# Kernel tuning notes

Hardware: AMD Instinct MI355X
Metric: run time of the kernel (lower is better)

Reference implementation:

```python
"""Hybrid chunk-causal streaming-encoder block (Hymba-style parallel head groups).

One trunk layer (DEPTH = 1), over all SEQ positions at once:
  mod  = SiLU(c) @ W_ada + b_ada -> adaLN (shift, scale, gate) for the mixer and the FFN sub-layer
  h    = RMSNorm(x) * (1 + scale) + shift
  P    = h @ W_in  (single combined input projection; columns partitioned as
         [conv B | conv C | conv h | MLA q-latent | MLA kv-latent | MLA rotary key])
  conv group : B * causal_depthwise_conv3(C * h_conv)           (D_MODEL/2 channels, 8 groups)
  MLA group  : multi-head latent attention, low-rank q and kv, decoupled rotary key,
               block-causal chunk mask (CHUNK = 64), swept in 128-query blocks
  x    = x + gate * W_out(concat(groupRMS(conv), groupRMS(MLA)))
  h2   = RMSNorm(x) * (1 + scale2) + shift2
  x    = x + gate2 * PEER(h2)   (product-key retrieval over 128^2 single-neuron experts)
  y    = RMSNorm(x)

Inputs: x (BATCH, SEQ, D_MODEL) f32, c (BATCH, D_MODEL) f32, per-layer weights with leading DEPTH axis.
Output: (BATCH, SEQ, D_MODEL).
"""
import jax, jax.numpy as jnp
from jax import lax
import numpy as np

D_MODEL = 2048
BATCH = 4
SEQ = 2048
DEPTH = 1

CHUNK = 64
Q_BLOCK = 128
D_CONV = D_MODEL // 2
CONV_GROUPS = 8
CONV_K = 3
QK_NOPE = 128
QK_ROPE = 64
V_HEAD = 128
MLA_HEADS = (D_MODEL // 2) // V_HEAD
D_ATTN_OUT = MLA_HEADS * V_HEAD
Q_LORA = D_MODEL // 4
KV_LORA = D_MODEL // 4
ROPE_THETA = 10000.0
D_MIX = D_CONV + D_ATTN_OUT
IN_SPLIT_SIZES = (D_CONV, D_CONV, D_CONV, Q_LORA, KV_LORA, QK_ROPE)
IN_COLS = sum(IN_SPLIT_SIZES)
PEER_HEADS = 8
PEER_N_KEYS = 128
PEER_N_EXPERTS = PEER_N_KEYS * PEER_N_KEYS
PEER_QDIM = 256
PEER_TOPK = 16
PEER_TOKEN_BLOCK = 128
N_MOD = 6
EPS = 1e-6
NEG_INF = -1e30


def rms_norm(x, g):
    x32 = x.astype(jnp.float32)
    y = x32 * lax.rsqrt(jnp.mean(x32 * x32, axis=-1, keepdims=True) + EPS)
    return (y * g.astype(jnp.float32)).astype(x.dtype)


def group_rms_norm(x, g, n_groups):
    shp = x.shape
    xg = x.reshape(shp[:-1] + (n_groups, shp[-1] // n_groups)).astype(jnp.float32)
    y = xg * lax.rsqrt(jnp.mean(xg * xg, axis=-1, keepdims=True) + EPS)
    return (y.reshape(shp) * g.astype(jnp.float32)).astype(x.dtype)


def rope_tables(seq, dim):
    inv = 1.0 / (ROPE_THETA ** (jnp.arange(0, dim, 2, dtype=jnp.float32) / dim))
    ang = jnp.arange(seq, dtype=jnp.float32)[:, None] * inv[None, :]
    return jnp.cos(ang), jnp.sin(ang)


def apply_rope(x, cos, sin):
    x32 = x.astype(jnp.float32)
    x1, x2 = jnp.split(x32, 2, axis=-1)
    out = jnp.concatenate([x1 * cos - x2 * sin, x2 * cos + x1 * sin], axis=-1)
    return out.astype(x.dtype)


def short_conv_mixer(b_gate, c_gate, h, conv_w):
    z = c_gate * h
    seq = z.shape[1]
    zp = jnp.pad(z, ((0, 0), (CONV_K - 1, 0), (0, 0)))
    y = conv_w[0] * zp[:, 0:seq]
    for k in range(1, CONV_K):
        y = y + conv_w[k] * zp[:, k:k + seq]
    return b_gate * y


def mla_attention(q_lat, kv_lat, k_rope_raw, g_q_lat, w_uq, g_kv_lat, w_ukv):
    bsz, seq, _ = q_lat.shape
    q = (rms_norm(q_lat, g_q_lat) @ w_uq).reshape(bsz, seq, MLA_HEADS, QK_NOPE + QK_ROPE)
    q_nope, q_rope = q[..., :QK_NOPE], q[..., QK_NOPE:]
    kv = (rms_norm(kv_lat, g_kv_lat) @ w_ukv).reshape(bsz, seq, MLA_HEADS, QK_NOPE + V_HEAD)
    k_nope, v = kv[..., :QK_NOPE], kv[..., QK_NOPE:]
    cos, sin = rope_tables(seq, QK_ROPE)
    q_rope = apply_rope(q_rope, cos[None, :, None, :], sin[None, :, None, :])
    k_rope = apply_rope(k_rope_raw, cos[None], sin[None])
    scale = (QK_NOPE + QK_ROPE) ** -0.5
    chunk_id = jnp.arange(seq) // CHUNK
    outs = []
    for blk in range(seq // Q_BLOCK):
        q0, q1 = blk * Q_BLOCK, (blk + 1) * Q_BLOCK
        s = (jnp.einsum('bqhd,bkhd->bhqk', q_nope[:, q0:q1], k_nope[:, :q1])
             + jnp.einsum('bqhr,bkr->bhqk', q_rope[:, q0:q1], k_rope[:, :q1])).astype(jnp.float32) * scale
        mask = chunk_id[None, :q1] <= chunk_id[q0:q1, None]
        s = jnp.where(mask, s, NEG_INF)
        p = jax.nn.softmax(s, axis=-1).astype(v.dtype)
        outs.append(jnp.einsum('bhqk,bkhd->bqhd', p, v[:, :q1]))
    o = jnp.concatenate(outs, axis=1)
    return o.reshape(bsz, seq, D_ATTN_OUT)


def peer_ffn(h, w_q, sub_keys, u_tab, v_tab):
    bsz, seq, d = h.shape
    q = (h @ w_q).reshape(bsz, seq, PEER_HEADS, 2, PEER_QDIM // 2)
    scores = jnp.einsum('bshpd,hpnd->bshpn', q, sub_keys).astype(jnp.float32)
    top_v, top_i = lax.top_k(scores, PEER_TOPK)
    cand = top_v[..., 0, :, None] + top_v[..., 1, None, :]
    cand = cand.reshape(bsz, seq, PEER_HEADS, PEER_TOPK * PEER_TOPK)
    best_v, best_i = lax.top_k(cand, PEER_TOPK)
    i1 = jnp.take_along_axis(top_i[..., 0, :], best_i // PEER_TOPK, axis=-1)
    i2 = jnp.take_along_axis(top_i[..., 1, :], best_i % PEER_TOPK, axis=-1)
    expert = i1 * PEER_N_KEYS + i2
    gate = jax.nn.softmax(best_v, axis=-1).astype(h.dtype)
    n_sel = PEER_HEADS * PEER_TOPK
    n_blk = (bsz * seq) // PEER_TOKEN_BLOCK
    hb = h.reshape(n_blk, PEER_TOKEN_BLOCK, d)
    eb = expert.reshape(n_blk, PEER_TOKEN_BLOCK, n_sel)
    gb = gate.reshape(n_blk, PEER_TOKEN_BLOCK, n_sel)

    def token_block(args):
        hx, ids, g = args
        u = u_tab[ids]
        a = jnp.einsum('td,tnd->tn', hx, u)
        act = jax.nn.gelu(a, approximate=False) * g
        return jnp.einsum('tn,tnd->td', act, v_tab[ids])

    out = lax.map(token_block, (hb, eb, gb))
    return out.reshape(bsz, seq, d)


def setup_inputs(seed: int = 0) -> dict:
    key = jax.random.key(seed)
    ks = jax.random.split(key, 20)
    f32 = jnp.float32
    nrm = lambda k, shape, s: jax.random.normal(k, shape, f32) * s
    gain = lambda k, shape: 1.0 + 0.02 * jax.random.normal(k, shape, f32)
    L = DEPTH
    return {
        'x': jax.random.normal(ks[0], (BATCH, SEQ, D_MODEL), f32),
        'c': jax.random.normal(ks[1], (BATCH, D_MODEL), f32),
        'w_ada': nrm(ks[2], (L, D_MODEL, N_MOD * D_MODEL), 0.5 * D_MODEL ** -0.5),
        'b_ada': nrm(ks[3], (L, N_MOD * D_MODEL), 0.02),
        'g_norm_mix': gain(ks[4], (L, D_MODEL)),
        'w_in': nrm(ks[5], (L, D_MODEL, IN_COLS), D_MODEL ** -0.5),
        'conv_w': nrm(ks[6], (L, CONV_K, D_CONV), CONV_K ** -0.5),
        'g_q_lat': gain(ks[7], (L, Q_LORA)),
        'w_uq': nrm(ks[8], (L, Q_LORA, MLA_HEADS * (QK_NOPE + QK_ROPE)), Q_LORA ** -0.5),
        'g_kv_lat': gain(ks[9], (L, KV_LORA)),
        'w_ukv': nrm(ks[10], (L, KV_LORA, MLA_HEADS * (QK_NOPE + V_HEAD)), KV_LORA ** -0.5),
        'g_out_conv': gain(ks[11], (L, D_CONV)),
        'g_out_attn': gain(ks[12], (L, D_ATTN_OUT)),
        'w_out': nrm(ks[13], (L, D_MIX, D_MODEL), D_MIX ** -0.5),
        'g_norm_ffn': gain(ks[14], (L, D_MODEL)),
        'peer_w_q': nrm(ks[15], (L, D_MODEL, PEER_HEADS * PEER_QDIM), D_MODEL ** -0.5),
        'peer_sub_keys': nrm(ks[16], (L, PEER_HEADS, 2, PEER_N_KEYS, PEER_QDIM // 2), (PEER_QDIM // 2) ** -0.5),
        'peer_u': nrm(ks[17], (L, PEER_N_EXPERTS, D_MODEL), D_MODEL ** -0.5),
        'peer_v': nrm(ks[18], (L, PEER_N_EXPERTS, D_MODEL), PEER_HEADS ** -0.5),
        'g_final': gain(ks[19], (D_MODEL,)),
    }


def reference(x, c, w_ada, b_ada, g_norm_mix, w_in, conv_w, g_q_lat, w_uq, g_kv_lat, w_ukv,
              g_out_conv, g_out_attn, w_out, g_norm_ffn, peer_w_q, peer_sub_keys, peer_u, peer_v, g_final):
    split_at = np.cumsum(IN_SPLIT_SIZES)[:-1].tolist()
    c_act = jax.nn.silu(c)
    for l in range(DEPTH):
        mod = c_act @ w_ada[l] + b_ada[l]
        sh_m, sc_m, gt_m, sh_f, sc_f, gt_f = [m[:, None, :] for m in jnp.split(mod, N_MOD, axis=-1)]
        h = rms_norm(x, g_norm_mix[l]) * (1 + sc_m) + sh_m
        proj = h @ w_in[l]
        b_g, c_g, h_c, q_lat, kv_lat, k_rope_raw = jnp.split(proj, split_at, axis=-1)
        conv_out = short_conv_mixer(b_g, c_g, h_c, conv_w[l])
        attn_out = mla_attention(q_lat, kv_lat, k_rope_raw, g_q_lat[l], w_uq[l],
                                 g_kv_lat[l], w_ukv[l])
        merged = jnp.concatenate([group_rms_norm(conv_out, g_out_conv[l], CONV_GROUPS),
                                  group_rms_norm(attn_out, g_out_attn[l], MLA_HEADS)], axis=-1)
        x = x + gt_m * (merged @ w_out[l])
        h2 = rms_norm(x, g_norm_ffn[l]) * (1 + sc_f) + sh_f
        x = x + gt_f * peer_ffn(h2, peer_w_q[l], peer_sub_keys[l], peer_u[l], peer_v[l])
    return rms_norm(x, g_final)
```

## Files before the change

### kernel.hip

```cpp
#include <hip/hip_runtime.h>
#include <cstdio>
#include <cstdint>

#ifndef N_LAUNCH_PER_PHASE
#define N_LAUNCH_PER_PHASE 0
#endif

#define DI __device__ __forceinline__
typedef unsigned short u16;
typedef __attribute__((ext_vector_type(8))) short bf16x8;
typedef __attribute__((ext_vector_type(16))) float f32x16;
typedef __attribute__((ext_vector_type(2))) __bf16 bf2_t;
typedef __attribute__((ext_vector_type(2))) float f2_t;
typedef __attribute__((ext_vector_type(4))) unsigned u32x4;
typedef __attribute__((ext_vector_type(2))) unsigned u32x2;
typedef __attribute__((ext_vector_type(4))) float f32x4v;
DI float4 nt_load4(const float* p) { const f32x4v t = __builtin_nontemporal_load((const f32x4v*)p); return make_float4(t[0], t[1], t[2], t[3]); }
DI void nt_store4(void* p, unsigned a, unsigned b, unsigned c, unsigned d) { const u32x4 t = {a, b, c, d}; __builtin_nontemporal_store(t, (u32x4*)p); }
#define MFMA(a, b, c) __builtin_amdgcn_mfma_f32_32x32x16_bf16((a), (b), (c), 0, 0, 0)

constexpr int T_ = 8192, D_ = 2048, S_ = 2048;
constexpr int INC = 4160;
constexpr float EPS = 1e-6f;
constexpr int NPH = 13;
// ... 526 lines not shown
  norm_rows<false, false>(p.in[0], p.in[4], lm, 0, (u16*)(p.ws + WS_H), nullptr, nullptr, row0, 4, row0 + rpb);
}

constexpr int CTR_TILE = 3520, CTR_CHUNK = 3584;
DI int grab(unsigned* ctr, char* smem) {
  __syncthreads();
  if (threadIdx.x == 0) *(volatile unsigned*)(smem + 8) = atomicAdd(ctr, 1u);
  __syncthreads();
  return (int)*(volatile unsigned*)(smem + 8);
}
DI void uv_chunk(const Params& p, int c) {
#pragma unroll 1
  for (int i = 0; i < 4; ++i) {
    const int item = c * 4 + i;
    if (item < 4096) i8_rows_item(p.in[17], (unsigned char*)(p.ws + WS_U), (float*)(p.ws + WS_USC), item);
    else fp8_rows_item(p.in[18], (unsigned char*)(p.ws + WS_V), (float*)(p.ws + WS_VSC), item - 4096);
  }
}
DI void phase2(const Params& p, char* smem, int rep) {
  const u16* H = (const u16*)(p.ws + WS_H); const u16* W = (const u16*)(p.ws + WS_WINT); u16* P = (u16*)(p.ws + WS_P); float* SSQ = (float*)(p.ws + WS_SSQ);
  (void)rep;
  for (int it = blockIdx.x; it < 64 * 32; it += gridDim.x) {
    const int tn = it / 64, tm = it % 64;
    gemm_tile<true>(H, D_, W, D_, D_, tm * 128, tn * 128, smem, [&](f32x16 (&acc)[2][2], int mb, int nb, int r, int hi) __attribute__((always_inline)) {
#pragma unroll
      for (int mi = 0; mi < 2; ++mi)
#pragma unroll
        for (int ni = 0; ni < 2; ++ni)
#pragma unroll
          for (int g = 0; g < 4; ++g) {
            const int row = mb + mi * 32 + r, col = nb + ni * 32 + hi * 4 + 8 * g;
            *(uint2*)(P + (size_t)row * INC + col) = make_uint2(pk2(acc[mi][ni][4 * g], acc[mi][ni][4 * g + 1]), pk2(acc[mi][ni][4 * g + 2], acc[mi][ni][4 * g + 3]));
          }
      if (nb >= 3072) {
#pragma unroll
        for (int mi = 0; mi < 2; ++mi) {
          float ss = 0.f;
#pragma unroll
          for (int ni = 0; ni < 2; ++ni)
#pragma unroll
            for (int i = 0; i < 16; ++i) ss += acc[mi][ni][i] * acc[mi][ni][i];
          ss += __shfl_xor(ss, 32);
          if (hi == 0) SSQ[(size_t)(mb + mi * 32 + r) * 16 + ((nb - 3072) >> 6)] = ss;
        }
      }
    });
  }
}

DI void phase3(const Params& p, char* smem) {
  const u16* P = (const u16*)(p.ws + WS_P);
  u16* Q = (u16*)(p.ws + WS_Q); u16* Kb = (u16*)(p.ws + WS_K); u16* VT = (u16*)(p.ws + WS_VT); u16* MG = (u16*)(p.ws + WS_MG);
  const float2* rope = (const float2*)(p.ws + WS_ROPE); const float* SSQ = (const float*)(p.ws + WS_SSQ);
  float* rs = (float*)(smem + 16 + 2 * 2 * 128 * 72 * 2);
  constexpr int NQ = 64 * 12, NKV = 64 * 16, NKR = 1024, NCV = 1024;
  const float qscale = 0.07216878364870322f * 1.4426950408889634f;
  const int G = (int)gridDim.x, bid = (int)blockIdx.x;
  if (bid < 64) {
    for (int tm = bid; tm < 64; tm += 64) {
      gemm_tile<true>((const u16*)(p.ws + WS_H), D_, (const u16*)(p.ws + WS_WINT), D_, D_, tm * 128, 4096, smem, [&](f32x16 (&acc)[2][2], int mb, int nb, int r, int hi) __attribute__((always_inline)) {
        if (nb != 4096) return;
#pragma unroll
        for (int mi = 0; mi < 2; ++mi) {
          const int row = mb + mi * 32 + r, pos = row & (S_ - 1);
#pragma unroll
          for (int g = 0; g < 4; ++g) {
            const int j = hi * 4 + 8 * g;
            float a0[4], a1[4];
#pragma unroll
            for (int e = 0; e < 4; ++e) {
              const float2 cs = rope[pos * 32 + j + e];
              const float x1 = acc[mi][0][4 * g + e], x2 = acc[mi][1][4 * g + e];
              a0[e] = x1 * cs.x - x2 * cs.y; a1[e] = x2 * cs.x + x1 * cs.y;
            }
            const uint2 lo = make_uint2(pk2(a0[0], a0[1]), pk2(a0[2], a0[3])), hi2 = make_uint2(pk2(a1[0], a1[1]), pk2(a1[2], a1[3]));
#pragma unroll
            for (int h = 0; h < 8; ++h) { *(uint2*)(Kb + (size_t)row * 1536 + h * 192 + 128 + j) = lo; *(uint2*)(Kb + (size_t)row * 1536 + h * 192 + 160 + j) = hi2; }
          }
        }
      });
    }
  }
  const int t_begin = bid < 64 ? NQ + NKV : bid - 64, t_step = G - 64;
  for (int itx = 0; itx < 2; ++itx)
  for (int it = (itx == 0 ? t_begin : NQ + NKV + NKR + bid); it < (itx == 0 ? NQ + NKV : NQ + NKV + NKR + NCV); it += (itx == 0 ? t_step : G)) {
    if (it < NQ) {
      const int tn = it / 64, tm = it % 64;
      __syncthreads();
      if (threadIdx.x < 128) { const float4* sp = (const float4*)(SSQ + (size_t)(tm * 128 + threadIdx.x) * 16); const float4 a = sp[0], b = sp[1]; rs[threadIdx.x] = rsqrtf((((a.x + a.y) + (a.z + a.w)) + ((b.x + b.y) + (b.z + b.w))) * (1.f / 512.f) + EPS); }
      gemm_tile<true>(P + 3072, INC, (const u16*)(p.ws + WS_WUQT), 512, 512, tm * 128, tn * 128, smem, [&](f32x16 (&acc)[2][2], int mb, int nb, int r, int hi) __attribute__((always_inline)) {
        const bool is_rope = ((nb >> 6) % 3) == 2;
#pragma unroll
        for (int mi = 0; mi < 2; ++mi) {
          const int row = mb + mi * 32 + r;
          const float sc = rs[row - tm * 128] * qscale;
          const int pos = row & (S_ - 1);
#pragma unroll
          for (int g = 0; g < 4; ++g) {
            const int j = hi * 4 + 8 * g;
            float a0[4], a1[4];
#pragma unroll
            for (int e = 0; e < 4; ++e) { a0[e] = acc[mi][0][4 * g + e] * sc; a1[e] = acc[mi][1][4 * g + e] * sc; }
            if (is_rope) {
#pragma unroll
              for (int e = 0; e < 4; ++e) {
                const float2 cs = rope[pos * 32 + j + e];
                const float x1 = a0[e], x2 = a1[e];
                a0[e] = x1 * cs.x - x2 * cs.y; a1[e] = x2 * cs.x + x1 * cs.y;
              }
            }
            *(uint2*)(Q + (size_t)row * 1536 + nb + j) = make_uint2(pk2(a0[0], a0[1]), pk2(a0[2], a0[3]));
            *(uint2*)(Q + (size_t)row * 1536 + nb + 32 + j) = make_uint2(pk2(a1[0], a1[1]), pk2(a1[2], a1[3]));
          }
        }
      });
    } else if (it < NQ + NKV) {
      const int j2 = it - NQ, tn = j2 / 64, tm = j2 % 64;
      __syncthreads();
      if (threadIdx.x < 128) { const float4* sp = (const float4*)(SSQ + (size_t)(tm * 128 + threadIdx.x) * 16 + 8); const float4 a = sp[0], b = sp[1]; rs[threadIdx.x] = rsqrtf((((a.x + a.y) + (a.z + a.w)) + ((b.x + b.y) + (b.z + b.w))) * (1.f / 512.f) + EPS); }
      const int head = tn >> 1;
      if ((tn & 1) == 0) {
        gemm_tile<true>(P + 3584, INC, (const u16*)(p.ws + WS_WUKVT), 512, 512, tm * 128, tn * 128, smem, [&](f32x16 (&acc)[2][2], int mb, int nb, int r, int hi) __attribute__((always_inline)) {
#pragma unroll
          for (int mi = 0; mi < 2; ++mi) {
            const int row = mb + mi * 32 + r;
            const float sc = rs[row - tm * 128];
#pragma unroll
            for (int ni = 0; ni < 2; ++ni)
#pragma unroll
              for (int g = 0; g < 4; ++g) {
                const int d = (nb & 127) + ni * 32 + hi * 4 + 8 * g;
                *(uint2*)(Kb + (size_t)row * 1536 + head * 192 + d) = make_uint2(pk2(acc[mi][ni][4 * g] * sc, acc[mi][ni][4 * g + 1] * sc), pk2(acc[mi][ni][4 * g + 2] * sc, acc[mi][ni][4 * g + 3] * sc));
              }
          }
        });
      } else {
        gemm_tile<false>(P + 3584, INC, (const u16*)(p.ws + WS_WUKVT), 512, 512, tm * 128, tn * 128, smem, [&](f32x16 (&acc)[2][2], int mb, int nb, int r, int hi) __attribute__((always_inline)) {
#pragma unroll
          for (int mi = 0; mi < 2; ++mi)
#pragma unroll
            for (int g = 0; g < 4; ++g) {
              const int row0 = mb + mi * 32 + hi * 4 + 8 * g;
              const float s0 = rs[row0 - tm * 128], s1 = rs[row0 + 1 - tm * 128], s2 = rs[row0 + 2 - tm * 128], s3 = rs[row0 + 3 - tm * 128];
              const int b = row0 >> 11, t = row0 & (S_ - 1);
#pragma unroll
              for (int ni = 0; ni < 2; ++ni) {
                const int d = (nb & 127) + ni * 32 + r;
                *(uint2*)(VT + ((size_t)((b * 8 + head) * 128 + d)) * S_ + t) = make_uint2(pk2(acc[mi][ni][4 * g] * s0, acc[mi][ni][4 * g + 1] * s1), pk2(acc[mi][ni][4 * g + 2] * s2, acc[mi][ni][4 * g + 3] * s3));
              }
            }
        });
      }
    } else if (it < NQ + NKV + NKR) {
      const int j2 = it - NQ - NKV;
      const int row = j2 * 8 + (threadIdx.x >> 5), j = threadIdx.x & 31, pos = row & (S_ - 1);
      const float x1 = bflo((unsigned)P[(size_t)row * INC + 4096 + j]), x2 = bflo((unsigned)P[(size_t)row * INC + 4096 + 32 + j]);
      const float2 cs = rope[pos * 32 + j];
      const float o1 = x1 * cs.x - x2 * cs.y, o2 = x2 * cs.x + x1 * cs.y;
      const u16 b1 = (u16)(pk2(o1, 0.f) & 0xffffu), b2 = (u16)(pk2(o2, 0.f) & 0xffffu);
#pragma unroll
      for (int h = 0; h < 8; ++h) { Kb[(size_t)row * 1536 + h * 192 + 128 + j] = b1; Kb[(size_t)row * 1536 + h * 192 + 160 + j] = b2; }
    } else {
      const int j2 = it - NQ - NKV - NKR;
      const int wi = j2 * 4 + (threadIdx.x >> 6), lane = threadIdx.x & 63;
      const int g = wi & 7, run = wi >> 3;
      const int row0 = run * 16, t0 = row0 & (S_ - 1);
      const int ch = g * 128 + lane * 2;
      const float* cw = p.in[6];
      const float w00 = cw[ch], w01 = cw[ch + 1], w10 = cw[1024 + ch], w11 = cw[1024 + ch + 1], w20 = cw[2048 + ch], w21 = cw[2048 + ch + 1];
      float zm1a = 0.f, zm1b = 0.f, zm2a = 0.f, zm2b = 0.f;
      if (t0 > 0) {
        const unsigned c1 = *(const unsigned*)(P + (size_t)(row0 - 1) * INC + 1024 + ch), h1 = *(const unsigned*)(P + (size_t)(row0 - 1) * INC + 2048 + ch);
        const unsigned c2 = *(const unsigned*)(P + (size_t)(row0 - 2) * INC + 1024 + ch), h2 = *(const unsigned*)(P + (size_t)(row0 - 2) * INC + 2048 + ch);
        zm1a = bflo(c1) * bflo(h1); zm1b = bfhi(c1) * bfhi(h1); zm2a = bflo(c2) * bflo(h2); zm2b = bfhi(c2) * bfhi(h2);
      }
#pragma unroll 4
      for (int tt = 0; tt < 16; ++tt) {
        const size_t ro = (size_t)(row0 + tt) * INC;
        const unsigned bb = *(const unsigned*)(P + ro + ch), cc = *(const unsigned*)(P + ro + 1024 + ch), hh = *(const unsigned*)(P + ro + 2048 + ch);
        const float za = bflo(cc) * bflo(hh), zb = bfhi(cc) * bfhi(hh);
        const float ya = bflo(bb) * (w00 * zm2a + w10 * zm1a + w20 * za), yb = bfhi(bb) * (w01 * zm2b + w11 * zm1b + w21 * zb);
        zm2a = zm1a; zm2b = zm1b; zm1a = za; zm1b = zb;
        const float ss = wave_sum(ya * ya + yb * yb);
        const float rstd = rsqrtf(ss * (1.f / 128.f) + EPS);
        *(unsigned*)(MG + (size_t)(row0 + tt) * D_ + ch) = pk2(ya * rstd, yb * rstd);
      }
    }
  }
}

DI void phase4(const Params& p, char* smem) {
  const u16* Q = (const u16*)(p.ws + WS_Q); const u16* Kb = (const u16*)(p.ws + WS_K); const u16* VT = (const u16*)(p.ws + WS_VT);
  u16* MG = (u16*)(p.ws + WS_MG);
  u16* Ks = (u16*)(smem + 16);
  u16* Vs = Ks + 64 * 200;
  float* mrg = (float*)(smem + 16);
  const int tid = threadIdx.x, lane = tid & 63, w = tid >> 6, qh = w & 1, kh = w >> 1, r = lane & 31, hi = lane >> 5;
  for (int it = blockIdx.x; it < 512; it += gridDim.x) {
    const int xq = it & 7, jq = it >> 3, bh = xq + 8 * (jq >> 4);
    const int pi = jq & 15, h = bh & 7, b = bh >> 3;
    for (int sub = 0; sub < 2; ++sub) {
      const int c = sub ? (31 - pi) : pi;
      const size_t qrow = (size_t)b * S_ + c * 64 + qh * 32 + r;
      bf16x8 qf[12];
#pragma unroll
      for (int ks = 0; ks < 12; ++ks) qf[ks] = *(const bf16x8*)(Q + qrow * 1536 + h * 192 + ks * 16 + hi * 8);
      f32x16 O[4];
#pragma unroll
      for (int dt = 0; dt < 4; ++dt)
#pragma unroll
        for (int i = 0; i < 16; ++i) O[dt][i] = 0.f;
      float m = -1e30f, l = 0.f;
      u32x4 kr[6]; u32x4 vr[4];
      const u16* kg = Kb + ((size_t)b * S_ + (tid >> 2)) * 1536 + h * 192 + (tid & 3) * 8;
      const u16* vg = VT + ((size_t)((b * 8 + h) * 128 + (tid >> 1))) * S_ + (tid & 1) * 8;
      u16* ksw = Ks + (tid >> 2) * 200 + (tid & 3) * 8;
      u16* vsw = Vs + (tid >> 1) * 68 + (tid & 1) * 8;
      auto load_tile = [&]() __attribute__((always_inline)) {
#pragma unroll
        for (int i = 0; i < 6; ++i) kr[i] = *(const u32x4*)(kg + i * 32);
#pragma unroll
        for (int i = 0; i < 4; ++i) vr[i] = *(const u32x4*)(vg + i * 16);
        kg += 64 * 1536; vg += 64;
      };
      load_tile();
      for (int kt = 0; kt <= c; ++kt) {
        __syncthreads();
#pragma unroll
        for (int i = 0; i < 6; ++i) *(u32x4*)(ksw + i * 32) = kr[i];
#pragma unroll
        for (int i = 0; i < 4; ++i) { u32x2 lo2 = {vr[i][0], vr[i][1]}, hi2 = {vr[i][2], vr[i][3]}; *(u32x2*)(vsw + i * 16) = lo2; *(u32x2*)(vsw + i * 16 + 4) = hi2; }
        __syncthreads();
        if (kt < c) load_tile();
        f32x16 s;
#pragma unroll
        for (int i = 0; i < 16; ++i) s[i] = 0.f;
        const u16* kp = Ks + (kh * 32 + r) * 200 + hi * 8;
        {
          bf16x8 kf[4];
#pragma unroll
          for (int i = 0; i < 4; ++i) kf[i] = *(const bf16x8*)(kp + i * 16);
#pragma unroll
          for (int ks = 0; ks < 12; ++ks) {
            __builtin_amdgcn_sched_barrier(0);
            s = MFMA(kf[ks & 3], qf[ks], s);
            if (ks + 4 < 12) kf[ks & 3] = *(const bf16x8*)(kp + (ks + 4) * 16);
          }
          __builtin_amdgcn_sched_barrier(0);
        }
        bf16x8 vf0[4];
#pragma unroll
        for (int dt = 0; dt < 4; ++dt) {
          const u16* vp = Vs + (dt * 32 + r) * 68 + kh * 32 + 4 * hi;
          const u32x2 v0 = *(const u32x2*)vp, v1 = *(const u32x2*)(vp + 8);
          const u32x4 vv = {v0[0], v0[1], v1[0], v1[1]};
          vf0[dt] = __builtin_bit_cast(bf16x8, vv);
        }
        float mx = s[0];
#pragma unroll
        for (int i = 1; i < 16; ++i) mx = fmaxf(mx, s[i]);
        mx = fmaxf(mx, __shfl_xor(mx, 32));
        const float mn = fmaxf(m, mx);
        const float alpha = __builtin_amdgcn_exp2f(m - mn);
        const bool resc = __builtin_amdgcn_ballot_w64(mn > m) != 0ull;
        m = mn;
        float rsum = 0.f;
#pragma unroll
        for (int i = 0; i < 16; ++i) { s[i] = __builtin_amdgcn_exp2f(s[i] - mn); rsum += s[i]; }
        l = l * alpha + rsum;
// ... 20 lines not shown
          for (int dt = 0; dt < 4; ++dt) O[dt] = MFMA(vf0[dt], pf0, O[dt]);
#pragma unroll
          for (int dt = 0; dt < 4; ++dt) O[dt] = MFMA(vf1[dt], pf1, O[dt]);
        }
      }
      l += __shfl_xor(l, 32);
      __syncthreads();
      float* mq = mrg + qh * 66 * 64;
      if (kh == 1) {
#pragma unroll
        for (int dt = 0; dt < 4; ++dt)
#pragma unroll
          for (int i = 0; i < 16; ++i) mq[(dt * 16 + i) * 64 + lane] = O[dt][i];
        mq[64 * 64 + lane] = m; mq[65 * 64 + lane] = l;
      }
      __syncthreads();
      if (kh == 0) {
        const float m1 = mq[64 * 64 + lane], l1 = mq[65 * 64 + lane];
        const float mt = fmaxf(m, m1), a0 = exp2f(m - mt), a1 = exp2f(m1 - mt);
        const float inv = 1.f / (l * a0 + l1 * a1);
        float ss = 0.f;
#pragma unroll
        for (int dt = 0; dt < 4; ++dt)
#pragma unroll
          for (int i = 0; i < 16; ++i) { const float o = (O[dt][i] * a0 + mq[(dt * 16 + i) * 64 + lane] * a1) * inv; O[dt][i] = o; ss += o * o; }
        ss += __shfl_xor(ss, 32);
        const float rstd = rsqrtf(ss * (1.f / 128.f) + EPS);
#pragma unroll
        for (int dt = 0; dt < 4; ++dt)
#pragma unroll
          for (int g = 0; g < 4; ++g) {
            const int d = dt * 32 + hi * 4 + 8 * g;
            *(uint2*)(MG + qrow * D_ + 1024 + h * 128 + d) = make_uint2(pk2(O[dt][4 * g] * rstd, O[dt][4 * g + 1] * rstd), pk2(O[dt][4 * g + 2] * rstd, O[dt][4 * g + 3] * rstd));
          }
      }
    }
  }
}

DI void phase5(const Params& p, char* smem) {
  const u16* MG = (const u16*)(p.ws + WS_MG); const u16* W = (const u16*)(p.ws + WS_WOUTT);
  const float* X = p.in[0]; const float* mod = (const float*)(p.ws + WS_MOD); u16* X1 = (u16*)(p.ws + WS_X1);
  for (int it = blockIdx.x; it < 64 * 16; it += gridDim.x) {
    const int tn = it / 64, tm = it % 64;
    gemm_tile<true>(MG, D_, W, D_, D_, tm * 128, tn * 128, smem, [&](f32x16 (&acc)[2][2], int mb, int nb, int r, int hi) __attribute__((always_inline)) {
#pragma unroll
      for (int mi = 0; mi < 2; ++mi) {
        const int row = mb + mi * 32 + r, b = row >> 11;
        const float* gt = mod + b * 12288 + 2 * 2048;
#pragma unroll
        for (int ni = 0; ni < 2; ++ni)
#pragma unroll
          for (int g = 0; g < 4; ++g) {
            const int col = nb + ni * 32 + hi * 4 + 8 * g;
            const float4 xv = *(const float4*)(X + (size_t)row * D_ + col), gv = *(const float4*)(gt + col);
            float4 o;
            o.x = xv.x + gv.x * acc[mi][ni][4 * g]; o.y = xv.y + gv.y * acc[mi][ni][4 * g + 1]; o.z = xv.z + gv.z * acc[mi][ni][4 * g + 2]; o.w = xv.w + gv.w * acc[mi][ni][4 * g + 3];
            *(uint2*)(X1 + (size_t)row * D_ + col) = make_uint2(pk2(o.x, o.y), pk2(o.z, o.w));
          }
      }
    });
  }
}

DI void phase7(const Params& p, char* smem) {
  const u16* H2 = (const u16*)(p.ws + WS_H); const u16* W = (const u16*)(p.ws + WS_WQT); u16* PQ = (u16*)(p.ws + WS_P);
  for (int it = blockIdx.x; it < 64 * 16; it += gridDim.x) {
    const int tn = it / 64, tm = it % 64;
    gemm_tile<true>(H2, D_, W, D_, D_, tm * 128, tn * 128, smem, [&](f32x16 (&acc)[2][2], int mb, int nb, int r, int hi) __attribute__((always_inline)) {
#pragma unroll
      for (int mi = 0; mi < 2; ++mi)
#pragma unroll
        for (int ni = 0; ni < 2; ++ni)
#pragma unroll
          for (int g = 0; g < 4; ++g) {
            const int row = mb + mi * 32 + r, col = nb + ni * 32 + hi * 4 + 8 * g;
            *(uint2*)(PQ + (size_t)row * D_ + col) = make_uint2(pk2(acc[mi][ni][4 * g], acc[mi][ni][4 * g + 1]), pk2(acc[mi][ni][4 * g + 2], acc[mi][ni][4 * g + 3]));
          }
    });
  }
}

DI unsigned f2ord(float v) { unsigned u = __float_as_uint(v); return u ^ ((unsigned)((int)u >> 31) | 0x80000000u); }
#define TOPK_INSERT(keys, x) { _Pragma("unroll") for (int _j = 0; _j < 16; ++_j) { const unsigned _h = max(keys[_j], x); x = min(keys[_j], x); keys[_j] = _h; } }
DI void phase8(const Params& p, char* smem) {
  const u16* PQ = (const u16*)(p.ws + WS_P); const u16* SK = (const u16*)(p.ws + WS_SK);
  int* IDS = (int*)(p.ws + WS_IDS); float* GATE = (float*)(p.ws + WS_GATE);
  float* sc = (float*)(smem + 16);
  const int tid = threadIdx.x, lane = tid & 63, w = tid >> 6, r = lane & 31, hi = lane >> 5;
  for (int it = blockIdx.x; it < 128 * 8; it += gridDim.x) {
    const int h = it & 7, tile = it >> 3;
    const int pp = w >> 1, rh = w & 1;
    __syncthreads();
    {
      f32x16 acc[4];
#pragma unroll
      for (int nt = 0; nt < 4; ++nt)
#pragma unroll
        for (int i = 0; i < 16; ++i) acc[nt][i] = 0.f;
      const u16* ap = PQ + (size_t)(tile * 64 + rh * 32 + r) * D_ + h * 256 + pp * 128 + hi * 8;
      const u16* bp = SK + ((size_t)(h * 2 + pp) * 128 + r) * 128 + hi * 8;
#pragma unroll
      for (int ks = 0; ks < 8; ++ks) {
        const bf16x8 af = *(const bf16x8*)(ap + ks * 16);
#pragma unroll
        for (int nt = 0; nt < 4; ++nt) { const bf16x8 bf = *(const bf16x8*)(bp + nt * 32 * 128 + ks * 16); acc[nt] = MFMA(af, bf, acc[nt]); }
      }
#pragma unroll
      for (int nt = 0; nt < 4; ++nt)
#pragma unroll
        for (int i = 0; i < 16; ++i) sc[(pp * 64 + rh * 32 + hi * 4 + (i & 3) + 8 * (i >> 2)) * 129 + nt * 32 + r] = acc[nt][i];
    }
    __syncthreads();
    {
      const int rowi = tid & 127, half = tid >> 7;
      float* row = sc + rowi * 129;
      unsigned* mk = (unsigned*)(smem + 16 + 128 * 129 * 4);
      unsigned keys[16];
#pragma unroll
      for (int j = 0; j < 16; ++j) keys[j] = 0u;
#pragma unroll 4
      for (int n2 = 0; n2 < 64; ++n2) {
        const int n = half * 64 + n2;
        unsigned x = (f2ord(row[n]) & 0xFFFFFF80u) | (unsigned)(127 - n);
        TOPK_INSERT(keys, x);
      }
      if (half == 1) {
#pragma unroll
        for (int j = 0; j < 16; ++j) mk[j * 128 + rowi] = keys[j];
      }
      __syncthreads();
      if (half == 0) {
#pragma unroll
        for (int j = 0; j < 16; ++j) { unsigned x = mk[j * 128 + rowi]; TOPK_INSERT(keys, x); }
        float vals[16];
#pragma unroll
        for (int j = 0; j < 16; ++j) vals[j] = row[127 - (keys[j] & 127u)];
#pragma unroll
        for (int j = 0; j < 16; ++j) { row[j] = vals[j]; row[16 + j] = __int_as_float((int)(127 - (keys[j] & 127u))); }
      }
    }
    __syncthreads();
    if (tid < 64) {
      const float* ra = sc + tid * 129; const float* rb = sc + (64 + tid) * 129;
      float a[16], bq[16];
#pragma unroll
      for (int j = 0; j < 16; ++j) { a[j] = ra[j]; bq[j] = rb[j]; }
      unsigned keys[16];
#pragma unroll
      for (int j = 0; j < 16; ++j) keys[j] = 0u;
#pragma unroll
      for (int i = 0; i < 16; ++i)
#pragma unroll
        for (int j = 0; j < 16; ++j)
          if ((i + 1) * (j + 1) <= 16) {
            unsigned x = (f2ord(a[i] + bq[j]) & 0xFFFFFF00u) | (unsigned)(255 - (i * 16 + j));
            TOPK_INSERT(keys, x);
          }
      float bv[16]; int ex[16];
      float mx = -1e30f;
#pragma unroll
      for (int q = 0; q < 16; ++q) {
        const int flat = 255 - (int)(keys[q] & 255u), i = flat >> 4, j = flat & 15;
        bv[q] = ra[i] + rb[j];
        ex[q] = __float_as_int(ra[16 + i]) * 128 + __float_as_int(rb[16 + j]);
        mx = fmaxf(mx, bv[q]);
      }
      float sum = 0.f;
#pragma unroll
      for (int q = 0; q < 16; ++q) { bv[q] = __expf(bv[q] - mx); sum += bv[q]; }
      const float inv = 1.f / sum;
      const size_t o = (size_t)(tile * 64 + tid) * 128 + h * 16;
#pragma unroll
      for (int q = 0; q < 16; q += 4) {
        *(int4*)(IDS + o + q) = make_int4(ex[q], ex[q + 1], ex[q + 2], ex[q + 3]);
        *(float4*)(GATE + o + q) = make_float4(bv[q] * inv, bv[q + 1] * inv, bv[q + 2] * inv, bv[q + 3] * inv);
      }
    }
  }
}

constexpr int CTR_UQ = 4096, CTR_VQ = 4608;
DI f2_t cvt8lo(unsigned w) { return __builtin_amdgcn_cvt_pk_f32_fp8(w, false); }
DI f2_t cvt8hi(unsigned w) { return __builtin_amdgcn_cvt_pk_f32_fp8(w, true); }
template <class F>
DI void xcd_queue(unsigned* ctrs, int nchunks, char* smem, F&& f) {
  const int x0 = (int)(xb_xcc_id() & 7u);
#pragma unroll 1
  for (int k = 0; k < 8; ++k) {
// ... 108 lines not shown
      for (int d = 0; d < 4; ++d) { ov[4 * d] = o[2 * d].x; ov[4 * d + 1] = o[2 * d].y; ov[4 * d + 2] = o[2 * d + 1].x; ov[4 * d + 3] = o[2 * d + 1].y; }
      float q8[8], q4[4];
#pragma unroll
      for (int k = 0; k < 8; ++k) q8[k] = (b5 ? ov[8 + k] : ov[k]) + __shfl_xor(b5 ? ov[k] : ov[8 + k], 32);
#pragma unroll
      for (int k = 0; k < 4; ++k) q4[k] = (b4 ? q8[4 + k] : q8[k]) + __shfl_xor(b4 ? q8[k] : q8[4 + k], 16);
      *(uint2*)(OUTP + (size_t)tok * D_ + s * 256 + l15 * 16 + 8 * b5 + 4 * b4) = make_uint2(pk2(q4[0], q4[1]), pk2(q4[2], q4[3]));
    }
  });
}

DI void phase12(const Params& p) {
  const u16* X1 = (const u16*)(p.ws + WS_X1); const u16* OUTP = (const u16*)(p.ws + WS_OUTP);
  const float* mod = (const float*)(p.ws + WS_MOD); const float* gfin = p.in[19];
  const int lane = threadIdx.x & 63, w = threadIdx.x >> 6;
  for (int row = blockIdx.x * 4 + w; row < T_; row += gridDim.x * 4) {
    const float* gt = mod + (row >> 11) * 12288 + 5 * 2048;
    float4 v[8];
    float ss = 0.f;
#pragma unroll
    for (int j = 0; j < 8; ++j) {
      const int d = j * 256 + lane * 4;
      const uint2 xb2 = *(const uint2*)(X1 + (size_t)row * D_ + d);
      const float4 xv = make_float4(bflo(xb2.x), bfhi(xb2.x), bflo(xb2.y), bfhi(xb2.y)), gv = *(const float4*)(gt + d);
      const uint2 ob = *(const uint2*)(OUTP + (size_t)row * D_ + d);
      const float4 ov = make_float4(bflo(ob.x), bfhi(ob.x), bflo(ob.y), bfhi(ob.y));
      v[j] = make_float4(xv.x + gv.x * ov.x, xv.y + gv.y * ov.y, xv.z + gv.z * ov.z, xv.w + gv.w * ov.w);
      ss += v[j].x * v[j].x + v[j].y * v[j].y + v[j].z * v[j].z + v[j].w * v[j].w;
    }
    ss = wave_sum(ss);
    const float rstd = rsqrtf(ss * (1.f / D_) + EPS);
#pragma unroll
    for (int j = 0; j < 8; ++j) {
      const int d = j * 256 + lane * 4;
      const float4 gv = *(const float4*)(gfin + d);
      { const f32x4v t = {v[j].x * rstd * gv.x, v[j].y * rstd * gv.y, v[j].z * rstd * gv.z, v[j].w * rstd * gv.w}; __builtin_nontemporal_store(t, (f32x4v*)(p.out + (size_t)row * D_ + d)); }
    }
  }
}

DI void phase6(const Params& p) {
  norm_rows<true, true>((const float*)(p.ws + WS_X1), p.in[14], (const float*)(p.ws + WS_MOD) + 3 * 2048, 12288, (u16*)(p.ws + WS_H), (unsigned char*)(p.ws + WS_H2Q), (float*)(p.ws + WS_HSC), (int)blockIdx.x * 4, (int)gridDim.x * 4, T_);
}

__global__ void __launch_bounds__(256, 2) mega(Params p) {
  extern __shared__ __attribute__((aligned(16))) char smem[];
  XcdBarrier xb;
  const bool multi = (p.ph_hi - p.ph_lo) > 1;
  if (multi) {
    if (threadIdx.x == 0) *(uint4*)smem = make_uint4(0u, 0u, 0u, 0u);
    __syncthreads();
    xb = xcd_barrier_post((unsigned*)(p.ws + WS_BAR), (volatile LAS unsigned*)smem);
  }
#ifndef PHMASK
#define PHMASK 0x1fff
#endif
#ifndef REPMASK
#define REPMASK 0
#endif
  int rep = 0;
  constexpr int CTR_BG = 3776, BG_CHUNKS = 4096;
  auto bg_unit = [&]() __attribute__((always_inline)) -> bool {
    const int c = grab((unsigned*)(p.ws + WS_BAR) + CTR_BG, smem);
    if (c >= BG_CHUNKS) return false;
#pragma unroll 1
    for (int i = 0; i < 2; ++i) {
      const int item = c * 2 + i;
      const bool isu = item < 4096;
      conv_rows_item(isu ? p.in[17] : p.in[18], (unsigned char*)(p.ws + (isu ? WS_U : WS_V)), (float*)(p.ws + (isu ? WS_USC : WS_VSC)), isu ? item : item - 4096, isu);
    }
    return true;
  };
#define RUN_PHASE(n, call) if (p.ph_lo <= (n) && (n) < p.ph_hi) { \
    if ((n) > p.ph_lo) { if ((n) <= 7) xcd_barrier_bg(xb, smem, bg_unit); else xcd_barrier(xb); } \
    if (PHMASK & (1 << (n))) { call; if (REPMASK & (1 << (n))) { xcd_barrier(xb); rep = 1; call; rep = 0; } } \
    if ((n) == 7) { while (bg_unit()) {} } }
  RUN_PHASE(0, phase0(p, smem))
  RUN_PHASE(1, phase1(p, smem))
#ifdef BARX
  for (int i = 0; i < BARX; ++i) xcd_barrier(xb);
#endif
  RUN_PHASE(2, phase2(p, smem, rep))
  RUN_PHASE(3, phase3(p, smem))
  RUN_PHASE(4, phase4(p, smem))
  RUN_PHASE(5, phase5(p, smem))
  RUN_PHASE(6, phase6(p))
  RUN_PHASE(7, phase7(p, smem))
  RUN_PHASE(8, phase8(p, smem))
  RUN_PHASE(9, phase9(p, smem, rep))
  RUN_PHASE(10, phase10(p))
  RUN_PHASE(11, phase11(p, smem, rep))
  RUN_PHASE(12, phase12(p))
}

extern "C" void kernel_launch(void* const* d_in, const int* in_sizes, int n_in, void* d_out, int out_size, void* d_ws, size_t ws_size, hipStream_t stream) {
  static int grid = 0;
  if (grid == 0) {
    if (n_in != 20 || ws_size < WS_END) { fprintf(stderr, "kernel_launch: unexpected n_in %d / ws_size %zu (need %zu)\n", n_in, ws_size, (size_t)WS_END); grid = -1; return; }
    int dev = 0, cus = 0, per_cu = 0;
    hipGetDevice(&dev);
    hipDeviceGetAttribute(&cus, hipDeviceAttributeMultiprocessorCount, dev);
    hipFuncSetAttribute((const void*)mega, hipFuncAttributeMaxDynamicSharedMemorySize, LDS_BYTES);
    hipOccupancyMaxActiveBlocksPerMultiprocessor(&per_cu, (const void*)mega, 256, LDS_BYTES);
    if (per_cu < 1) { fprintf(stderr, "kernel_launch: occupancy query says %d\n", per_cu); per_cu = 1; }
    if (per_cu > 2) per_cu = 2;
    grid = cus * per_cu;
    fprintf(stderr, "kernel_launch: grid %d (%d per CU)\n", grid, per_cu);
  }
  if (grid < 0) return;
  Params p{};
  for (int i = 0; i < 20; ++i) p.in[i] = (const float*)d_in[i];
  p.out = (float*)d_out; p.ws = (char*)d_ws;
#if N_LAUNCH_PER_PHASE
  p.coop = 0;
  for (int ph = 0; ph < NPH; ++ph) {
    p.ph_lo = ph; p.ph_hi = ph + 1;
    hipLaunchKernelGGL(mega, dim3(grid), dim3(256), LDS_BYTES, stream, p);
  }
#else
  hipMemsetAsync((char*)d_ws + WS_BAR, 0, WS_MOD, stream);
  p.coop = 0; p.ph_lo = 0; p.ph_hi = NPH;
  void* args[] = {&p};
  hipError_t e = hipLaunchCooperativeKernel((const void*)mega, dim3(grid), dim3(256), args, LDS_BYTES, stream);
  if (e != hipSuccess) fprintf(stderr, "cooperative launch failed: %s (grid %d)\n", hipGetErrorString(e), grid);
#endif
}
```

Measured before the change: 1.122 ms.

## Move conv mixer to phase 4, vectorize it, use med3 top-k, batch PEER score loads

Drops the rope-key and conv items from phase 3's tail loop. The conv mixer becomes a separate routine run at the start of phase 4, using 8-channel vectorized loads and stores and 8-row runs with a 16-lane shuffle reduction. The rope-key items are removed outright, apparently covered by the existing epilogue that writes rotary keys. The top-k insertion switches to a med3-based network, and the PEER score GEMM preloads its A fragments and batches B loads between scheduling barriers. The aim is to shorten phase 3's critical tail and cut instruction count in phase 8, at the cost of more register pressure and added work in phase 4.

Result: no change. 1.101 ms (-1.9%).

```diff
diff --git a/kernel.hip b/kernel.hip
--- a/kernel.hip
+++ b/kernel.hip
@@ -632,8 +632,7 @@
     }
   }
   const int t_begin = bid < 64 ? NQ + NKV : bid - 64, t_step = G - 64;
-  for (int itx = 0; itx < 2; ++itx)
-  for (int it = (itx == 0 ? t_begin : NQ + NKV + NKR + bid); it < (itx == 0 ? NQ + NKV : NQ + NKV + NKR + NCV); it += (itx == 0 ? t_step : G)) {
+  for (int it = t_begin; it < NQ + NKV; it += t_step) {
     if (it < NQ) {
       const int tn = it / 64, tm = it % 64;
       __syncthreads();
@@ -701,40 +700,57 @@
             }
         });
       }
-    } else if (it < NQ + NKV + NKR) {
-      const int j2 = it - NQ - NKV;
-      const int row = j2 * 8 + (threadIdx.x >> 5), j = threadIdx.x & 31, pos = row & (S_ - 1);
-      const float x1 = bflo((unsigned)P[(size_t)row * INC + 4096 + j]), x2 = bflo((unsigned)P[(size_t)row * INC + 4096 + 32 + j]);
-      const float2 cs = rope[pos * 32 + j];
-      const float o1 = x1 * cs.x - x2 * cs.y, o2 = x2 * cs.x + x1 * cs.y;
-      const u16 b1 = (u16)(pk2(o1, 0.f) & 0xffffu), b2 = (u16)(pk2(o2, 0.f) & 0xffffu);
-#pragma unroll
-      for (int h = 0; h < 8; ++h) { Kb[(size_t)row * 1536 + h * 192 + 128 + j] = b1; Kb[(size_t)row * 1536 + h * 192 + 160 + j] = b2; }
-    } else {
-      const int j2 = it - NQ - NKV - NKR;
-      const int wi = j2 * 4 + (threadIdx.x >> 6), lane = threadIdx.x & 63;
-      const int g = wi & 7, run = wi >> 3;
-      const int row0 = run * 16, t0 = row0 & (S_ - 1);
-      const int ch = g * 128 + lane * 2;
-      const float* cw = p.in[6];
-      const float w00 = cw[ch], w01 = cw[ch + 1], w10 = cw[1024 + ch], w11 = cw[1024 + ch + 1], w20 = cw[2048 + ch], w21 = cw[2048 + ch + 1];
-      float zm1a = 0.f, zm1b = 0.f, zm2a = 0.f, zm2b = 0.f;
-      if (t0 > 0) {
-        const unsigned c1 = *(const unsigned*)(P + (size_t)(row0 - 1) * INC + 1024 + ch), h1 = *(const unsigned*)(P + (size_t)(row0 - 1) * INC + 2048 + ch);
-        const unsigned c2 = *(const unsigned*)(P + (size_t)(row0 - 2) * INC + 1024 + ch), h2 = *(const unsigned*)(P + (size_t)(row0 - 2) * INC + 2048 + ch);
-        zm1a = bflo(c1) * bflo(h1); zm1b = bfhi(c1) * bfhi(h1); zm2a = bflo(c2) * bflo(h2); zm2b = bfhi(c2) * bfhi(h2);
-      }
+    }
+  }
+}
+
+DI void conv_items(const Params& p) {
+  const u16* P = (const u16*)(p.ws + WS_P); u16* MG = (u16*)(p.ws + WS_MG);
+  const float* cw = p.in[6];
+  const int lane = threadIdx.x & 63;
+  for (int j2 = blockIdx.x; j2 < 512; j2 += gridDim.x) {
+    const int wv = j2 * 4 + (threadIdx.x >> 6);
+    const int quad = wv & 1, run = wv >> 1;
+    const int row0 = run * 8, t0 = row0 & (S_ - 1);
+    const int ch = (quad * 4 + (lane >> 4)) * 128 + (lane & 15) * 8;
+    float w0[8], w1[8], w2[8];
+#pragma unroll
+    for (int q = 0; q < 2; ++q) {
+      const float4 a = *(const float4*)(cw + ch + q * 4), b2 = *(const float4*)(cw + 1024 + ch + q * 4), c2 = *(const float4*)(cw + 2048 + ch + q * 4);
+      w0[q * 4] = a.x; w0[q * 4 + 1] = a.y; w0[q * 4 + 2] = a.z; w0[q * 4 + 3] = a.w;
+      w1[q * 4] = b2.x; w1[q * 4 + 1] = b2.y; w1[q * 4 + 2] = b2.z; w1[q * 4 + 3] = b2.w;
+      w2[q * 4] = c2.x; w2[q * 4 + 1] = c2.y; w2[q * 4 + 2] = c2.z; w2[q * 4 + 3] = c2.w;
+    }
+    float zm1[8], zm2[8];
+#pragma unroll
+    for (int e = 0; e < 8; ++e) { zm1[e] = 0.f; zm2[e] = 0.f; }
+    if (t0 > 0) {
+      const u32x4 c1 = *(const u32x4*)(P + (size_t)(row0 - 1) * INC + 1024 + ch), h1 = *(const u32x4*)(P + (size_t)(row0 - 1) * INC + 2048 + ch);
+      const u32x4 c2 = *(const u32x4*)(P + (size_t)(row0 - 2) * INC + 1024 + ch), h2 = *(const u32x4*)(P + (size_t)(row0 - 2) * INC + 2048 + ch);
+#pragma unroll
+      for (int d = 0; d < 4; ++d) {
+        zm1[2 * d] = bflo(c1[d]) * bflo(h1[d]); zm1[2 * d + 1] = bfhi(c1[d]) * bfhi(h1[d]);
+        zm2[2 * d] = bflo(c2[d]) * bflo(h2[d]); zm2[2 * d + 1] = bfhi(c2[d]) * bfhi(h2[d]);
+      }
+    }
 #pragma unroll 4
-      for (int tt = 0; tt < 16; ++tt) {
-        const size_t ro = (size_t)(row0 + tt) * INC;
-        const unsigned bb = *(const unsigned*)(P + ro + ch), cc = *(const unsigned*)(P + ro + 1024 + ch), hh = *(const unsigned*)(P + ro + 2048 + ch);
-        const float za = bflo(cc) * bflo(hh), zb = bfhi(cc) * bfhi(hh);
-        const float ya = bflo(bb) * (w00 * zm2a + w10 * zm1a + w20 * za), yb = bfhi(bb) * (w01 * zm2b + w11 * zm1b + w21 * zb);
-        zm2a = zm1a; zm2b = zm1b; zm1a = za; zm1b = zb;
-        const float ss = wave_sum(ya * ya + yb * yb);
-        const float rstd = rsqrtf(ss * (1.f / 128.f) + EPS);
-        *(unsigned*)(MG + (size_t)(row0 + tt) * D_ + ch) = pk2(ya * rstd, yb * rstd);
-      }
+    for (int tt = 0; tt < 8; ++tt) {
+      const size_t ro = (size_t)(row0 + tt) * INC;
+      const u32x4 bb = *(const u32x4*)(P + ro + ch), cc = *(const u32x4*)(P + ro + 1024 + ch), hh = *(const u32x4*)(P + ro + 2048 + ch);
+      float y[8];
+      float ss = 0.f;
+#pragma unroll
+      for (int d = 0; d < 4; ++d) {
+        const float za = bflo(cc[d]) * bflo(hh[d]), zb = bfhi(cc[d]) * bfhi(hh[d]);
+        y[2 * d] = bflo(bb[d]) * (w0[2 * d] * zm2[2 * d] + w1[2 * d] * zm1[2 * d] + w2[2 * d] * za);
+        y[2 * d + 1] = bfhi(bb[d]) * (w0[2 * d + 1] * zm2[2 * d + 1] + w1[2 * d + 1] * zm1[2 * d + 1] + w2[2 * d + 1] * zb);
+        zm2[2 * d] = zm1[2 * d]; zm2[2 * d + 1] = zm1[2 * d + 1]; zm1[2 * d] = za; zm1[2 * d + 1] = zb;
+        ss += y[2 * d] * y[2 * d] + y[2 * d + 1] * y[2 * d + 1];
+      }
+      ss += __shfl_xor(ss, 8); ss += __shfl_xor(ss, 4); ss += __shfl_xor(ss, 2); ss += __shfl_xor(ss, 1);
+      const float rstd = rsqrtf(ss * (1.f / 128.f) + EPS);
+      const u32x4 o = {pk2(y[0] * rstd, y[1] * rstd), pk2(y[2] * rstd, y[3] * rstd), pk2(y[4] * rstd, y[5] * rstd), pk2(y[6] * rstd, y[7] * rstd)};
+      *(u32x4*)(MG + (size_t)(row0 + tt) * D_ + ch) = o;
     }
   }
 }
@@ -921,7 +937,8 @@
 }
 
 DI unsigned f2ord(float v) { unsigned u = __float_as_uint(v); return u ^ ((unsigned)((int)u >> 31) | 0x80000000u); }
-#define TOPK_INSERT(keys, x) { _Pragma("unroll") for (int _j = 0; _j < 16; ++_j) { const unsigned _h = max(keys[_j], x); x = min(keys[_j], x); keys[_j] = _h; } }
+DI unsigned med3u(unsigned a, unsigned b, unsigned c) { return max(min(a, b), min(max(a, b), c)); }
+#define TOPK_INSERT(keys, x) { _Pragma("unroll") for (int _j = 15; _j >= 1; --_j) keys[_j] = med3u(keys[_j - 1], keys[_j], x); keys[0] = max(keys[0], x); }
 DI void phase8(const Params& p, char* smem) {
   const u16* PQ = (const u16*)(p.ws + WS_P); const u16* SK = (const u16*)(p.ws + WS_SK);
   int* IDS = (int*)(p.ws + WS_IDS); float* GATE = (float*)(p.ws + WS_GATE);
@@ -939,11 +956,22 @@
         for (int i = 0; i < 16; ++i) acc[nt][i] = 0.f;
       const u16* ap = PQ + (size_t)(tile * 64 + rh * 32 + r) * D_ + h * 256 + pp * 128 + hi * 8;
       const u16* bp = SK + ((size_t)(h * 2 + pp) * 128 + r) * 128 + hi * 8;
-#pragma unroll
-      for (int ks = 0; ks < 8; ++ks) {
-        const bf16x8 af = *(const bf16x8*)(ap + ks * 16);
-#pragma unroll
-        for (int nt = 0; nt < 4; ++nt) { const bf16x8 bf = *(const bf16x8*)(bp + nt * 32 * 128 + ks * 16); acc[nt] = MFMA(af, bf, acc[nt]); }
+      bf16x8 afr[8];
+#pragma unroll
+      for (int ks = 0; ks < 8; ++ks) afr[ks] = *(const bf16x8*)(ap + ks * 16);
+#pragma unroll
+      for (int hf = 0; hf < 2; ++hf) {
+        bf16x8 bfr[4][4];
+#pragma unroll
+        for (int k2 = 0; k2 < 4; ++k2)
+#pragma unroll
+          for (int nt = 0; nt < 4; ++nt) bfr[k2][nt] = *(const bf16x8*)(bp + nt * 32 * 128 + (hf * 4 + k2) * 16);
+        __builtin_amdgcn_sched_barrier(0);
+#pragma unroll
+        for (int k2 = 0; k2 < 4; ++k2)
+#pragma unroll
+          for (int nt = 0; nt < 4; ++nt) acc[nt] = MFMA(afr[hf * 4 + k2], bfr[k2][nt], acc[nt]);
+        __builtin_amdgcn_sched_barrier(0);
       }
 #pragma unroll
       for (int nt = 0; nt < 4; ++nt)
@@ -1218,7 +1246,7 @@
 #endif
   RUN_PHASE(2, phase2(p, smem, rep))
   RUN_PHASE(3, phase3(p, smem))
-  RUN_PHASE(4, phase4(p, smem))
+  RUN_PHASE(4, (conv_items(p), phase4(p, smem)))
   RUN_PHASE(5, phase5(p, smem))
   RUN_PHASE(6, phase6(p))
   RUN_PHASE(7, phase7(p, smem))
```
